# Performance work log

Hardware: AMD Instinct MI355X
Metric: run time of the kernel (lower is better)

The kernel has to match this reference:

```python
import math
import jax, jax.numpy as jnp
from jax import lax
import numpy as np

D_MODEL = 1024
BATCH = 16
SEQ = 2048
DEPTH = 2

CTX_LEN = 256
GRID_W = 64
BR_W = D_MODEL
HG_H = 8
HG_DK = BR_W // HG_H
HG_DV = BR_W // HG_H
GDN_H = 8
GDN_DK = BR_W // GDN_H
GDN_DV = BR_W // GDN_H
GDN_QKV = 2 * GDN_H * GDN_DK + GDN_H * GDN_DV
ML_H = 4
ML_DV = BR_W // ML_H
ML_DK = ML_DV // 2
HG_CHUNK = 32
CHUNK = 64
CONV_K = 3
EPS = 1e-6

IN_LAYOUT = (
    ("hg_q", HG_H * HG_DK), ("hg_i", HG_H * HG_DV),
    ("hg_fg_fwd", HG_H * HG_DK), ("hg_fg_bwd", HG_H * HG_DK), ("hg_z", HG_H * HG_DV),
    ("gdn_qkv", GDN_QKV), ("gdn_z", GDN_H * GDN_DV),
    ("gdn_beta_fwd", GDN_H), ("gdn_beta_bwd", GDN_H), ("gdn_a_fwd", GDN_H), ("gdn_a_bwd", GDN_H),
    ("ml_q", ML_H * ML_DK), ("ml_k", ML_H * ML_DK), ("ml_v", ML_H * ML_DV),
    ("ml_o", ML_H * ML_DV), ("ml_z", ML_H * ML_DV),
    ("ml_ig_fwd", ML_H), ("ml_ig_bwd", ML_H), ("ml_fg_fwd", ML_H), ("ml_fg_bwd", ML_H),
    ("gate_0", D_MODEL), ("gate_1", D_MODEL), ("gate_2", D_MODEL),
)
IN_NAMES = tuple(name for name, _ in IN_LAYOUT)
IN_OFFSETS = tuple(int(o) for o in np.cumsum([w for _, w in IN_LAYOUT])[:-1])
IN_DIM = int(sum(w for _, w in IN_LAYOUT))


F32 = jnp.float32


def rmsnorm(x, g):
    xf = x.astype(F32)
    y = xf * lax.rsqrt(jnp.mean(xf * xf, axis=-1, keepdims=True) + EPS)
    return (y * g.astype(F32)).astype(x.dtype)


def l2norm(a):
    return a * lax.rsqrt(jnp.sum(a * a, axis=-1, keepdims=True) + EPS)


def heads(a, n):
    B, T, _ = a.shape
    return a.reshape(B, T, n, -1).transpose(0, 2, 1, 3).astype(F32)


def gates(a):
    return jnp.swapaxes(a, 1, 2).astype(F32)


def head_norm(o, g):
    B, H, T, d = o.shape
    y = rmsnorm(o, g.reshape(H, 1, d))
    return y.transpose(0, 2, 1, 3).reshape(B, T, H * d)


def to_chunks(a, size):
    B, H, T = a.shape[:3]
    return jnp.moveaxis(a.reshape(B, H, T // size, size, *a.shape[3:]), 2, 0)


def from_chunks(a):
    a = jnp.moveaxis(a, 0, 2)
    B, H, n, C = a.shape[:4]
    return a.reshape(B, H, n * C, *a.shape[4:])


def adaln(cvec, w, b):
    m = jax.nn.silu(cvec) @ w + b
    return jnp.split(m, 3, axis=-1)


def conv_grid(a, w, rows):
    B, L, C = a.shape
    y = lax.conv_general_dilated(a.reshape(B, rows, GRID_W, C), w[:, :, None, :].astype(a.dtype),
                                 (1, 1), ((1, 1), (1, 1)),
                                 dimension_numbers=("NHWC", "HWIO", "NHWC"), feature_group_count=C)
    return y.reshape(B, L, C)


def conv_seq(a, w):
    C = a.shape[-1]
    return lax.conv_general_dilated(a, w[1][:, None, :].astype(a.dtype), (1,), ((1, 1),),
                                    dimension_numbers=("NWC", "WIO", "NWC"), feature_group_count=C)


def project(h, w_in, conv_w, rows):
    proj = h @ w_in
    p = dict(zip(IN_NAMES, jnp.split(proj, IN_OFFSETS, axis=-1)))
    qkv = p["gdn_qkv"]
    qkv = conv_grid(qkv, conv_w, rows) if rows is not None else conv_seq(qkv, conv_w)
    p["gdn_qkv"] = jax.nn.silu(qkv)
    return p


def bidir(scan_fn, ctx_fwd, lat_fwd, ctx_bwd, lat_bwd, state0):
    rev = lambda arrs: tuple(jnp.flip(a, axis=2) for a in arrs)
    o_cf, s_f = scan_fn(*ctx_fwd, state0)
    o_lf, _ = scan_fn(*lat_fwd, s_f)
    o_cb, s_b = scan_fn(*rev(ctx_bwd), state0)
    o_lb, _ = scan_fn(*rev(lat_bwd), s_b)
    return o_cf + jnp.flip(o_cb, axis=2), o_lf + jnp.flip(o_lb, axis=2)


def hgrn2_scan(q, k, v, logf, s0):
    causal = jnp.tril(jnp.ones((HG_CHUNK, HG_CHUNK), dtype=bool))[:, :, None]
    b = jnp.cumsum(to_chunks(logf, HG_CHUNK), axis=-2)

    def step(S, xs):
        qc, kc, vc, bc = xs
        o = jnp.einsum('bhtd,bhdv->bhtv', qc * jnp.exp(bc), S)
        dec = jnp.exp(jnp.where(causal, bc[:, :, :, None, :] - bc[:, :, None, :, :], -jnp.inf))
        att = jnp.einsum('bhtd,bhsd,bhtsd->bhts', qc, kc, dec)
        o = o + jnp.einsum('bhts,bhsv->bhtv', att, vc)
        b_end = bc[:, :, -1:, :]
        S = jnp.exp(b_end[:, :, 0, :, None]) * S + jnp.einsum('bhsd,bhsv->bhdv', kc * jnp.exp(b_end - bc), vc)
        return S, o

    S, o = lax.scan(step, s0, (to_chunks(q, HG_CHUNK), to_chunks(k, HG_CHUNK), to_chunks(v, HG_CHUNK), b))
    return from_chunks(o), S


def hgrn2_branch(p_ctx, p_lat, lb, onorm):
    lbh = lb.reshape(HG_H, 1, HG_DK)

    def stream(p):
        q, v = heads(p["hg_q"], HG_H), heads(p["hg_i"], HG_H)
        def direction(d):
            fx = heads(p["hg_fg_" + d], HG_H)
            logf = jnp.logaddexp(jnp.log(lbh), jnp.log1p(-lbh) + jax.nn.log_sigmoid(fx))
            k = (1.0 - lbh) * jax.nn.sigmoid(-fx)
            return (q, k, v, logf)
        return direction("fwd"), direction("bwd")

    (cf, cb), (lf, lbw) = stream(p_ctx), stream(p_lat)
    B = p_ctx["hg_q"].shape[0]
    s0 = jnp.zeros((B, HG_H, HG_DK, HG_DV), F32)
    o_c, o_l = bidir(hgrn2_scan, cf, lf, cb, lbw, s0)
    fin = lambda o, p: (head_norm(o, onorm) * jax.nn.silu(p["hg_z"].astype(F32))).astype(p["hg_z"].dtype)
    return fin(o_c, p_ctx), fin(o_l, p_lat)


def gdn_scan(q, k, v, beta, g, s0):
    q, k, v = to_chunks(q, CHUNK), to_chunks(k, CHUNK), to_chunks(v, CHUNK)
    beta, g = to_chunks(beta, CHUNK), to_chunks(g, CHUNK)
    G = jnp.cumsum(g, axis=-1)
    incl = jnp.tril(jnp.ones((CHUNK, CHUNK), dtype=bool))
    strict = jnp.tril(jnp.ones((CHUNK, CHUNK), dtype=bool), -1)
    L = jnp.exp(jnp.where(incl, G[..., :, None] - G[..., None, :], -jnp.inf))
    kb = k * beta[..., None]
    A = jnp.eye(CHUNK, dtype=F32) + jnp.where(strict, jnp.einsum('...td,...sd->...ts', kb, k) * L, 0.0)
    u = lax.linalg.triangular_solve(A, v * beta[..., None], left_side=True, lower=True, unit_diagonal=True)
    w = lax.linalg.triangular_solve(A, kb * jnp.exp(G)[..., None], left_side=True, lower=True, unit_diagonal=True)
    att = jnp.einsum('...td,...sd->...ts', q, k) * L
    qd = q * jnp.exp(G)[..., None]
    kd = k * jnp.exp(G[..., -1:] - G)[..., None]
    g_end = jnp.exp(G[..., -1])

    def step(S, xs):
        qd_c, kd_c, u_c, w_c, att_c, ge_c = xs
        v_new = u_c - jnp.einsum('bhtd,bhdv->bhtv', w_c, S)
        o = jnp.einsum('bhtd,bhdv->bhtv', qd_c, S) + jnp.einsum('bhts,bhsv->bhtv', att_c, v_new)
        S = ge_c[..., None, None] * S + jnp.einsum('bhsd,bhsv->bhdv', kd_c, v_new)
        return S, o

    S, o = lax.scan(step, s0, (qd, kd, u, w, att, g_end))
    return from_chunks(o), S


def gdn_branch(p_ctx, p_lat, a_log, dt_bias, onorm):
    qk_w = GDN_H * GDN_DK

    def stream(p):
        q, k, v = jnp.split(p["gdn_qkv"], [qk_w, 2 * qk_w], axis=-1)
        q = l2norm(heads(q, GDN_H)) * (GDN_DK ** -0.5)
        k = l2norm(heads(k, GDN_H))
        v = heads(v, GDN_H)
        def direction(d, i):
            beta = jax.nn.sigmoid(gates(p["gdn_beta_" + d]))
            g = -jnp.exp(a_log[i].astype(F32))[:, None] * jax.nn.softplus(
                gates(p["gdn_a_" + d]) + dt_bias[i].astype(F32)[:, None])
            return (q, k, v, beta, g)
        return direction("fwd", 0), direction("bwd", 1)

    (cf, cb), (lf, lbw) = stream(p_ctx), stream(p_lat)
    B = p_ctx["gdn_qkv"].shape[0]
    s0 = jnp.zeros((B, GDN_H, GDN_DK, GDN_DV), F32)
    o_c, o_l = bidir(gdn_scan, cf, lf, cb, lbw, s0)
    fin = lambda o, p: (head_norm(o, onorm) * jax.nn.silu(p["gdn_z"].astype(F32))).astype(p["gdn_z"].dtype)
    return fin(o_c, p_ctx), fin(o_l, p_lat)


def mlstm_scan(q, k, v, ig, lf, state0):
    q, k, v = to_chunks(q, CHUNK), to_chunks(k, CHUNK), to_chunks(v, CHUNK)
    ig, lf = to_chunks(ig, CHUNK), to_chunks(lf, CHUNK)
    incl = jnp.tril(jnp.ones((CHUNK, CHUNK), dtype=bool))
    F = jnp.cumsum(lf, axis=-1)
    D = jnp.where(incl, F[..., :, None] - F[..., None, :] + ig[..., None, :], -jnp.inf)
    D_max = jnp.max(D, axis=-1)
    qk = jnp.einsum('...td,...sd->...ts', q, k)
    F_end = F[..., -1]
    a = F_end[..., None] - F + ig
    a_max = jnp.max(a, axis=-1)

    def step(carry, xs):
        Cs, ns, ms = carry
        q_c, k_c, v_c, F_c, D_c, Dm_c, qk_c, a_c, am_c, Fe_c = xs
        inter = F_c + ms[..., None]
        mt = jnp.maximum(inter, Dm_c)
        wi = jnp.exp(inter - mt)
        P = jnp.exp(D_c - mt[..., None]) * qk_c
        num = wi[..., None] * jnp.einsum('bhtd,bhdv->bhtv', q_c, Cs) + jnp.einsum('bhts,bhsv->bhtv', P, v_c)
        den = wi * jnp.einsum('bhtd,bhd->bht', q_c, ns) + jnp.sum(P, axis=-1)
        h = num / jnp.maximum(jnp.abs(den), jnp.exp(-mt))[..., None]
        m_new = jnp.maximum(Fe_c + ms, am_c)
        ws = jnp.exp(a_c - m_new[..., None])
        dec = jnp.exp(Fe_c + ms - m_new)
        kw = k_c * ws[..., None]
        Cs = dec[..., None, None] * Cs + jnp.einsum('bhsd,bhsv->bhdv', kw, v_c)
        ns = dec[..., None] * ns + jnp.sum(kw, axis=-2)
        return (Cs, ns, m_new), h

    state, h = lax.scan(step, state0, (q, k, v, F, D, D_max, qk, a, a_max, F_end))
    return from_chunks(h), state


def mlstm_branch(p_ctx, p_lat, i_bias, f_bias, onorm):
    def stream(p):
        q = heads(p["ml_q"], ML_H) * (ML_DK ** -0.5)
        k, v = heads(p["ml_k"], ML_H), heads(p["ml_v"], ML_H)
        def direction(d, i):
            ig = gates(p["ml_ig_" + d]) + i_bias[i].astype(F32)[:, None]
            lf = jax.nn.log_sigmoid(gates(p["ml_fg_" + d]) + f_bias[i].astype(F32)[:, None])
            return (q, k, v, ig, lf)
        return direction("fwd", 0), direction("bwd", 1)

    (cf, cb), (lf, lbw) = stream(p_ctx), stream(p_lat)
    B = p_ctx["ml_q"].shape[0]
    s0 = (jnp.zeros((B, ML_H, ML_DK, ML_DV), F32), jnp.zeros((B, ML_H, ML_DK), F32), jnp.zeros((B, ML_H), F32))
    o_c, o_l = bidir(mlstm_scan, cf, lf, cb, lbw, s0)
    fin = lambda o, p: (head_norm(o, onorm) * jax.nn.sigmoid(p["ml_o"].astype(F32))
                        * jax.nn.silu(p["ml_z"].astype(F32))).astype(p["ml_z"].dtype)
    return fin(o_c, p_ctx), fin(o_l, p_lat)


def merge(branches, p, w_br, w_o):
    y = 0.0
# ... rest of the reference not shown
```

## Files before the change

### kernel.hip

```cpp
#include <hip/hip_runtime.h>
#include <hip/hip_bf16.h>
#include <hip/hip_cooperative_groups.h>
#include <cstdio>
namespace cg = cooperative_groups;

#define REP_PRE 1
#define REP_GIN 1
#define REP_SCAN 1
#define REP_MRG 1
#define REP_SYNC 0
#ifndef COOP
#define COOP 1
#endif

typedef unsigned short u16;
using bf16x8 = __attribute__((ext_vector_type(8))) short;
using f32x4 = __attribute__((ext_vector_type(4))) float;

constexpr int D = 1024;
constexpr int NB = 16;
constexpr int SEQ = 2048;
constexpr int CTX = 256;
constexpr int TPB = SEQ + CTX;
constexpr int GB = 4;
constexpr int NGRP = NB / GB;
constexpr int TG = GB * TPB;
constexpr int IN_DIM = 16432;
constexpr int NPAD = 16512;
constexpr int PLD = 16384;
constexpr int GLD = 64;
constexpr int TC = 32;
constexpr int C_HGQ = 0, C_HGI = 1024, C_HGF = 2048, C_HGZ = 4096;
constexpr int C_GQ = 5120, C_GK = 6144, C_GV = 7168, C_GZ = 8192;
constexpr int C_MQ = 9216, C_MK = 9728, C_MV = 10240, C_MO = 11264, C_MZ = 12288;
constexpr int C_GATE = 13312;

struct Params {
  const float *x, *c, *ctx, *c_ctx, *ada_w, *ada_b, *norm_g, *w_in, *hg_lb, *hg_onorm, *gdn_conv,
      *gdn_a_log, *gdn_dt_bias, *gdn_onorm, *ml_i_bias, *ml_f_bias, *ml_onorm, *w_branch, *w_out, *final_g;
  float* out;
  u16 *WinT, *WbrT, *WoT, *hbuf, *proj, *obuf;
  float *mod, *lb, *silc, *gates, *ctxs;
  unsigned* bar;
};

__device__ __forceinline__ u16 f2bf(float f) {
  unsigned u = __float_as_uint(f);
  u += 0x7fffu + ((u >> 16) & 1u);
  return (u16)(u >> 16);
}
__device__ __forceinline__ float bf2f(u16 h) { return __uint_as_float(((unsigned)h) << 16); }
__device__ __forceinline__ float sigmoidf_(float x) { return 1.f / (1.f + __expf(-x)); }
__device__ __forceinline__ float siluf_(float x) { return x / (1.f + __expf(-x)); }
__device__ __forceinline__ float softplusf_(float y) { return fmaxf(y, 0.f) + log1pf(__expf(-fabsf(y))); }
__device__ __forceinline__ float wave_sum(float v) {
#pragma unroll
  for (int o = 32; o >= 1; o >>= 1) v += __shfl_xor(v, o);
  return v;
}
__device__ __forceinline__ void unpack8(const uint4& u, float* f) {
  f[0] = __uint_as_float(u.x << 16); f[1] = __uint_as_float(u.x & 0xffff0000u);
  f[2] = __uint_as_float(u.y << 16); f[3] = __uint_as_float(u.y & 0xffff0000u);
  f[4] = __uint_as_float(u.z << 16); f[5] = __uint_as_float(u.z & 0xffff0000u);
  f[6] = __uint_as_float(u.w << 16); f[7] = __uint_as_float(u.w & 0xffff0000u);
}
__device__ __forceinline__ unsigned pack2(float a, float b) { return (unsigned)f2bf(a) | ((unsigned)f2bf(b) << 16); }

__device__ __forceinline__ int otid() { int t = threadIdx.x; asm volatile("" : "+v"(t)); return t; }
__device__ __forceinline__ int win_src_col(int np) {
  if (np < 9216) return np;
  if (np < 13312) return np + 32;
  if (np < 16384) return np + 48;
  if (np < 16416) return 9216 + (np - 16384);
  if (np < 16432) return 13344 + (np - 16416);
  return -1;
}

__device__ void ph_convert(const Params& p, int l, char* smem) {
  float (*tile)[65] = (float (*)[65])smem;
  const int tid = otid();
  for (int t = blockIdx.x; t < 5152; t += gridDim.x) {
    const float* src; long sld; u16* dst; int n0, k0, kind;
    if (t < 4128) { kind = 0; n0 = (t / 16) * 64; k0 = (t % 16) * 64; src = p.w_in + (long)l * D * IN_DIM; sld = IN_DIM; dst = p.WinT; }
    else if (t < 4896) { int u = t - 4128; int i = u / 256; u %= 256; kind = 1; n0 = (u / 16) * 64; k0 = (u % 16) * 64;
      src = p.w_branch + ((long)l * 3 + i) * D * D; sld = D; dst = p.WbrT + (long)i * D * D; }
    else { int u = t - 4896; kind = 1; n0 = (u / 16) * 64; k0 = (u % 16) * 64; src = p.w_out + (long)l * D * D; sld = D; dst = p.WoT; }
#pragma unroll 4
    for (int i = 0; i < 16; ++i) {
      int kk = (tid >> 6) + 4 * i, nn = tid & 63;
      int np = n0 + nn;
      int ns = kind == 0 ? win_src_col(np) : np;
      tile[kk][nn] = ns >= 0 ? src[(long)(k0 + kk) * sld + ns] : 0.f;
    }
    __syncthreads();
#pragma unroll 4
    for (int i = 0; i < 16; ++i) {
      int nn = (tid >> 6) + 4 * i, kk = tid & 63;
      dst[(long)(n0 + nn) * D + k0 + kk] = f2bf(tile[kk][nn]);
    }
    __syncthreads();
  }
}

__device__ void ph_prep_small(const Params& p) {
  int gt = blockIdx.x * blockDim.x + otid(), gs = gridDim.x * blockDim.x;
  for (int i = gt; i < 17 * D + 2 * D; i += gs) {
    if (i < 16 * D) p.silc[i] = siluf_(p.c[i]);
    else if (i < 17 * D) p.silc[i] = siluf_(p.c_ctx[i - 16 * D]);
    else {
      int j = i - 17 * D;
      if (j < D) p.lb[j] = 0.f;
      else { int ch = j - D; p.lb[j] = sigmoidf_(p.hg_lb[D + ch] - p.hg_lb[ch]); }
    }
  }
}

__device__ void ph_mod(const Params& p, char* smem) {
  float (*red)[17][64] = (float (*)[17][64])smem;
  const int tid = otid();
  const int kq = __builtin_amdgcn_readfirstlane(tid >> 6), cc = tid & 63;
  for (int u = blockIdx.x; u < 96; u += gridDim.x) {
    int l = u / 48, col = (u % 48) * 64 + cc;
    float acc[17];
#pragma unroll
    for (int r = 0; r < 17; ++r) acc[r] = 0.f;
    const float* w = p.ada_w + (long)l * D * 3072 + col;
    for (int k = kq * 256; k < kq * 256 + 256; ++k) {
      float wv = w[(long)k * 3072];
#pragma unroll
      for (int r = 0; r < 17; ++r) acc[r] += p.silc[r * D + k] * wv;
    }
#pragma unroll
    for (int r = 0; r < 17; ++r) red[kq][r][cc] = acc[r];
    __syncthreads();
    for (int i = tid; i < 17 * 64; i += 256) {
      int r = i / 64, c2 = i % 64;
      int colo = (u % 48) * 64 + c2;
      float s = red[0][r][c2] + red[1][r][c2] + red[2][r][c2] + red[3][r][c2] + p.ada_b[l * 3072 + colo];
      p.mod[((long)l * 17 + r) * 3072 + colo] = s;
    }
    __syncthreads();
  }
}

__device__ void ph_prenorm(const Params& p, int l, int g) {
  const int tid = otid();
  const int lane = tid & 63;
  const int gw = blockIdx.x * 4 + (tid >> 6), nw = gridDim.x * 4;
  for (int row = gw; row < TG; row += nw) {
    int bl = row / TPB, pp = row % TPB, b = g * GB + bl;
    const float* src; int mrow;
    if (pp < CTX) { src = (l == 0 ? p.ctx : p.ctxs) + ((long)b * CTX + pp) * D; mrow = 16; }
    else { src = (l == 0 ? p.x : p.out) + ((long)b * SEQ + (pp - CTX)) * D; mrow = b; }
    const float* md = p.mod + ((long)l * 17 + mrow) * 3072;
    float4 v[4]; float ss = 0.f;
#pragma unroll
    for (int i = 0; i < 4; ++i) {
      v[i] = ((const float4*)src)[lane + 64 * i];
      ss += v[i].x * v[i].x + v[i].y * v[i].y + v[i].z * v[i].z + v[i].w * v[i].w;
    }
    ss = wave_sum(ss);
    float rs = rsqrtf(ss * (1.f / D) + 1e-6f);
#pragma unroll
    for (int i = 0; i < 4; ++i) {
      int idx = (lane + 64 * i) * 4;
      float4 g4 = *(const float4*)(p.norm_g + l * D + idx);
      float4 sh = *(const float4*)(md + idx);
      float4 sc = *(const float4*)(md + D + idx);
      float h0 = v[i].x * rs * g4.x * (1.f + sc.x) + sh.x;
      float h1 = v[i].y * rs * g4.y * (1.f + sc.y) + sh.y;
      float h2 = v[i].z * rs * g4.z * (1.f + sc.z) + sh.z;
      float h3 = v[i].w * rs * g4.w * (1.f + sc.w) + sh.w;
      uint2 o; o.x = pack2(h0, h1); o.y = pack2(h2, h3);
      *(uint2*)(p.hbuf + (long)row * D + idx) = o;
    }
  }
}

template <int NF>
__device__ __forceinline__ void gemm_kloop(const u16* Ag, long lda, const u16* Bg, long ldb, int K, char* smem, f32x4 (&acc)[4][NF]) {
  const int tid = otid();
  const int wid = tid >> 6, lane = tid & 63, wr = wid >> 1, wc = wid & 1, fr = lane & 15, fq = lane >> 4;
  char* SA = smem; char* SB = smem + 8192;
  for (int t = 0; t < K / 32; ++t) {
#pragma unroll
    for (int i = 0; i < 2; ++i) {
      int b = tid * 16 + i * 4096, r = b / 64, c = (b % 64) / 2;
      __builtin_amdgcn_global_load_lds((const unsigned*)(Ag + (long)r * lda + t * 32 + c), (__attribute__((address_space(3))) unsigned*)(SA + b), 16, 0, 0);
      if (NF == 4 || i == 0)
        __builtin_amdgcn_global_load_lds((const unsigned*)(Bg + (long)r * ldb + t * 32 + c), (__attribute__((address_space(3))) unsigned*)(SB + b), 16, 0, 0);
    }
    asm volatile("s_waitcnt vmcnt(0)" ::: "memory");
    __syncthreads();
    bf16x8 At[4], Bl[NF];
#pragma unroll
    for (int m = 0; m < 4; ++m) At[m] = *(const bf16x8*)(SA + (wr * 64 + m * 16 + fr) * 64 + fq * 16);
#pragma unroll
    for (int n = 0; n < NF; ++n) Bl[n] = *(const bf16x8*)(SB + (wc * NF * 16 + n * 16 + fr) * 64 + fq * 16);
#pragma unroll
    for (int m = 0; m < 4; ++m)
#pragma unroll
      for (int n = 0; n < NF; ++n) acc[m][n] = __builtin_amdgcn_mfma_f32_16x16x32_bf16(At[m], Bl[n], acc[m][n], 0, 0, 0);
    __syncthreads();
  }
}

__device__ void ph_gemm_in(const Params& p, char* smem) {
  const int tid = otid();
  const int wid = tid >> 6, lane = tid & 63, wr = wid >> 1, wc = wid & 1, fr = lane & 15, fq = lane >> 4;
  for (int t = blockIdx.x; t < 72 * 129; t += gridDim.x) {
    int nt = t / 72, mt = t % 72;
    f32x4 acc[4][4];
#pragma unroll
    for (int m = 0; m < 4; ++m)
#pragma unroll
      for (int n = 0; n < 4; ++n) acc[m][n] = f32x4{0.f, 0.f, 0.f, 0.f};
    gemm_kloop<4>(p.hbuf + (long)mt * 128 * D, D, p.WinT + (long)nt * 128 * D, D, D, smem, acc);
    if (nt < 128) {
      u16* dbase; long dld; int cb;
      if (nt >= 40 && nt < 64) { dbase = p.obuf + (long)TG * 3072; dld = 3072; cb = (nt - 40) * 128; }
      else { dbase = p.proj; dld = PLD; cb = nt * 128; }
#pragma unroll
      for (int m = 0; m < 4; ++m)
#pragma unroll
        for (int n = 0; n < 4; ++n)
#pragma unroll
          for (int j = 0; j < 4; ++j) {
            int row = mt * 128 + wr * 64 + m * 16 + fq * 4 + j, col = cb + wc * 64 + n * 16 + fr;
            dbase[(long)row * dld + col] = f2bf(acc[m][n][j]);
          }
    } else if (wc == 0) {
#pragma unroll
      for (int m = 0; m < 4; ++m)
#pragma unroll
        for (int n = 0; n < 4; ++n)
#pragma unroll
          for (int j = 0; j < 4; ++j) {
            int row = mt * 128 + wr * 64 + m * 16 + fq * 4 + j, col = n * 16 + fr;
            p.gates[(long)row * GLD + col] = acc[m][n][j];
          }
    }
  }
}

__device__ void ph_conv(const Params& p, int l) {
  const int tid = otid();
  const int lane = tid & 63;
  const int gw = blockIdx.x * 4 + (tid >> 6), nw = gridDim.x * 4;
  const u16* stg = p.obuf + (long)TG * 3072;
  for (int task = gw; task < TG * 8; task += nw) {
    int row = task >> 3, h = task & 7;
    int bl = row / TPB, t = row % TPB;
    int part = lane >> 4, c8 = lane & 15;
    int chn = part * 1024 + h * 128 + c8 * 8;
    float val[8];
#pragma unroll
    for (int e = 0; e < 8; ++e) val[e] = 0.f;
    if (part < 3) {
      const float* cwb = p.gdn_conv + (long)l * 9 * 3072 + chn;
      if (t < CTX) {
#pragma unroll
        for (int jj = 0; jj < 3; ++jj) {
          int tt = t + jj - 1;
          if (tt >= 0 && tt < CTX) {
            uint4 raw = *(const uint4*)(stg + (long)(bl * TPB + tt) * 3072 + chn);
            float xv[8]; unpack8(raw, xv);
            float4 w0 = *(const float4*)(cwb + (3 + jj) * 3072), w1 = *(const float4*)(cwb + (3 + jj) * 3072 + 4);
            val[0] += xv[0] * w0.x; val[1] += xv[1] * w0.y; val[2] += xv[2] * w0.z; val[3] += xv[3] * w0.w;
            val[4] += xv[4] * w1.x; val[5] += xv[5] * w1.y; val[6] += xv[6] * w1.z; val[7] += xv[7] * w1.w;
          }
        }
      } else {
        int lt = t - CTX, rr0 = lt >> 6, cc0 = lt & 63;
#pragma unroll
        for (int ii = 0; ii < 3; ++ii) {
          int rr = rr0 + ii - 1;
          if (rr < 0 || rr >= 32) continue;
#pragma unroll
          for (int jj = 0; jj < 3; ++jj) {
            int cc = cc0 + jj - 1;
            if (cc < 0 || cc >= 64) continue;
            uint4 raw = *(const uint4*)(stg + (long)(bl * TPB + CTX + rr * 64 + cc) * 3072 + chn);
            float xv[8]; unpack8(raw, xv);
            float4 w0 = *(const float4*)(cwb + (ii * 3 + jj) * 3072), w1 = *(const float4*)(cwb + (ii * 3 + jj) * 3072 + 4);
            val[0] += xv[0] * w0.x; val[1] += xv[1] * w0.y; val[2] += xv[2] * w0.z; val[3] += xv[3] * w0.w;
            val[4] += xv[4] * w1.x; val[5] += xv[5] * w1.y; val[6] += xv[6] * w1.z; val[7] += xv[7] * w1.w;
          }
        }
      }
    }
    float ss = 0.f;
#pragma unroll
    for (int e = 0; e < 8; ++e) { val[e] = siluf_(val[e]); ss += val[e] * val[e]; }
    ss += __shfl_xor(ss, 1); ss += __shfl_xor(ss, 2); ss += __shfl_xor(ss, 4); ss += __shfl_xor(ss, 8);
    float scl = 1.f;
    if (part == 0) scl = rsqrtf(ss + 1e-6f) * 0.08838834764831845f;
    else if (part == 1) scl = rsqrtf(ss + 1e-6f);
    if (part < 3) {
      uint4 o;
      o.x = pack2(val[0] * scl, val[1] * scl); o.y = pack2(val[2] * scl, val[3] * scl);
      o.z = pack2(val[4] * scl, val[5] * scl); o.w = pack2(val[6] * scl, val[7] * scl);
      *(uint4*)(p.proj + (long)row * PLD + C_GQ + chn) = o;
    }
  }
}

struct ScanSmem {
  float q[TC][128];
  float k[TC][128];
  float f[TC][128];
  float v[TC][64];
  float sc[TC][4];
};

__device__ __forceinline__ int scan_row(int bl, int dir, int pos) {
  int t;
  if (pos < CTX) t = dir ? (CTX - 1 - pos) : pos;
  else { int u = pos - CTX; t = CTX + (dir ? (SEQ - 1 - u) : u); }
  return bl * TPB + t;
}

__device__ void scan_unit(const Params& p, int l, int g, int u, ScanSmem& sm) {
  const int tid = otid(), lane = tid & 63, w = tid >> 6;
  const int j = lane & 15, gq = lane >> 4;
  const int mixer = u / 128, r = u % 128;
  int bl, h, dir, vs;
  bl = r / 32;
  if (mixer < 2) { h = (r % 32) / 4; dir = (r % 4) / 2; vs = r % 2; }
  else { h = (r % 32) / 8; dir = (r % 8) / 4; vs = r % 4; }
  int cq, ck, cv, ocol;
  if (mixer == 0) { cq = C_HGQ + h * 128; ck = C_HGF + dir * 1024 + h * 128; cv = C_HGI + h * 128 + vs * 64; ocol = h * 128 + vs * 64; }
  else if (mixer == 1) { cq = C_GQ + h * 128; ck = C_GK + h * 128; cv = C_GV + h * 128 + vs * 64; ocol = 1024 + h * 128 + vs * 64; }
  else { cq = C_MQ + h * 128; ck = C_MK + h * 128; cv = C_MV + h * 256 + vs * 64; ocol = 2048 + h * 256 + vs * 64; }

  float S[32];
#pragma unroll
  for (int i = 0; i < 32; ++i) S[i] = 0.f;
  float n0 = 0.f, n1 = 0.f;
  float mstate = 0.f;
  float gA = 0.f, gDt = 0.f, ibias = 0.f, fbias = 0.f;
  if (mixer == 1) { gA = -__expf(p.gdn_a_log[l * 16 + dir * 8 + h]); gDt = p.gdn_dt_bias[l * 16 + dir * 8 + h]; }
  if (mixer == 2) { ibias = p.ml_i_bias[l * 8 + dir * 4 + h]; fbias = p.ml_f_bias[l * 8 + dir * 4 + h]; }

  __syncthreads();
  if (mixer == 1) {
    float* cw = &sm.f[0][0];
    for (int i = tid; i < 9 * 320; i += 256) {
      int tap = i / 320, lc = i % 320;
      int ch = lc < 128 ? (h * 128 + lc) : (lc < 256 ? (1024 + h * 128 + lc - 128) : (2048 + h * 128 + vs * 64 + lc - 256));
      cw[i] = p.gdn_conv[((long)l * 9 + tap) * 3072 + ch];
    }
    __syncthreads();
  }

  for (int ch0 = 0; ch0 < TPB / TC; ++ch0) {
    const int pos0 = ch0 * TC;
    const bool is_ctx = pos0 < CTX;
    __syncthreads();
    for (int idx = tid; idx < TC * 40; idx += 256) {
      int tok = idx / 40, cgp = idx % 40;
      int row = scan_row(bl, dir, pos0 + tok);
      int col, lc;
      if (cgp < 16) { col = cq + cgp * 8; lc = cgp * 8; }
      else if (cgp < 32) { col = ck + (cgp - 16) * 8; lc = 128 + (cgp - 16) * 8; }
      else { col = cv + (cgp - 32) * 8; lc = 256 + (cgp - 32) * 8; }
      float val[8];
      if (mixer != 1) {
        uint4 raw = *(const uint4*)(p.proj + (long)row * PLD + col);
        unpack8(raw, val);
      } else {
        const float* cw = &sm.f[0][0];
#pragma unroll
        for (int e = 0; e < 8; ++e) val[e] = 0.f;
        int t = row - bl * TPB;
        if (is_ctx) {
#pragma unroll
          for (int jj = 0; jj < 3; ++jj) {
            int tt = t + jj - 1;
            if (tt >= 0 && tt < CTX) {
              uint4 raw = *(const uint4*)(p.proj + (long)(bl * TPB + tt) * PLD + col);
              float xv[8]; unpack8(raw, xv);
              const float* wv = cw + (3 + jj) * 320 + lc;
#pragma unroll
              for (int e = 0; e < 8; ++e) val[e] += xv[e] * wv[e];
            }
          }
        } else {
          int lt = t - CTX, rr0 = lt >> 6, cc0 = lt & 63;
#pragma unroll
          for (int ii = 0; ii < 3; ++ii) {
            int rr = rr0 + ii - 1;
            if (rr < 0 || rr >= 32) continue;
#pragma unroll
// ... 459 lines not shown
      f32x4 acc[2];
      acc[0] = acc[1] = f32x4{0.f, 0.f, 0.f, 0.f};
      const u16* Qs = (mixer == 0) ? &sm.u.hg.QD[0][0] : &sm.QA[0][0];
#pragma unroll
      for (int kk = 0; kk < 4; ++kk) {
        bf16x8 a = ldf(Qs, 136, rt_o * 16 + fr, kk * 32 + fq * 8);
#pragma unroll
        for (int c = 0; c < 2; ++c) acc[c] = mfma16(a, ldf(&sm.ST[0][0], 136, (cp_o * 2 + c) * 16 + fr, kk * 32 + fq * 8), acc[c]);
      }
      float rs[4], fs[4];
#pragma unroll
      for (int j = 0; j < 4; ++j) {
        int t = rt_o * 16 + fq * 4 + j;
        if (mixer == 0) { rs[j] = 1.f; fs[j] = 1.f; }
        else if (mixer == 1) { rs[j] = __expf(sm.sc[t][0]); fs[j] = 1.f; }
        else { rs[j] = QS * __expf(mcar - sm.sc[t][2]); fs[j] = sm.sc[t][4]; }
      }
#pragma unroll
      for (int c = 0; c < 2; ++c)
#pragma unroll
        for (int j = 0; j < 4; ++j) acc[c][j] *= rs[j];
      {
        bf16x8 a = ldf(&sm.ATT[0][0], 40, rt_o * 16 + fr, fq * 8);
#pragma unroll
        for (int c = 0; c < 2; ++c) acc[c] = mfma16(a, ldf(&sm.XT[0][0], 40, (cp_o * 2 + c) * 16 + fr, fq * 8), acc[c]);
      }
#pragma unroll
      for (int j = 0; j < 4; ++j) {
        int t = rt_o * 16 + fq * 4 + j;
        int row = scan_row(bl, dir, pos0 + t);
        u16* dst = p.obuf + ((long)dir * TG + row) * 3072 + ocol;
#pragma unroll
        for (int c = 0; c < 2; ++c) dst[(cp_o * 2 + c) * 16 + fr] = f2bf(acc[c][j] * fs[j]);
      }
    }
    __syncthreads();
    {
      float dsc = 1.f;
      if (mixer == 1) dsc = __expf(sm.sc[31][0]);
      else if (mixer == 2) dsc = __expf(mcar - sm.sc[31][2]);
#pragma unroll
      for (int rt = 0; rt < 2; ++rt) {
        if (mixer == 0) {
          float4 d4 = *(const float4*)&sm.u.hg.dec[w * 32 + rt * 16 + fq * 4];
#pragma unroll
          for (int ct = 0; ct < 4; ++ct) { S[rt][ct][0] *= d4.x; S[rt][ct][1] *= d4.y; S[rt][ct][2] *= d4.z; S[rt][ct][3] *= d4.w; }
        } else {
#pragma unroll
          for (int ct = 0; ct < 4; ++ct) { S[rt][ct][0] *= dsc; S[rt][ct][1] *= dsc; S[rt][ct][2] *= dsc; S[rt][ct][3] *= dsc; }
        }
        bf16x8 a = ldf(&sm.KDT[0][0], 40, w * 32 + rt * 16 + fr, fq * 8);
#pragma unroll
        for (int ct = 0; ct < 4; ++ct) {
          S[rt][ct] = mfma16(a, ldf(&sm.XT[0][0], 40, ct * 16 + fr, fq * 8), S[rt][ct]);
          st4(&sm.ST[ct * 16 + fr][w * 32 + rt * 16 + fq * 4], S[rt][ct][0], S[rt][ct][1], S[rt][ct][2], S[rt][ct][3]);
        }
      }
      if (mixer == 2) {
        if (tid < 128) {
          float sum = 0.f;
#pragma unroll
          for (int e = 0; e < 32; ++e) sum += bf2f(sm.KDT[tid][e]);
          sm.u.ml.nvec[tid] = dsc * sm.u.ml.nvec[tid] + sum;
        }
        mcar = mnew;
      }
    }
    __syncthreads();
  }
}

#define MMA_MASK 7
__device__ void ph_scan(const Params& p, int l, int g, char* smem) {
  for (int u = blockIdx.x; u < 384; u += gridDim.x) {
    int mixer = u / 128;
#if MMA_MASK == 7
    scan_unit_mma(p, l, g, u, *(CSmem*)smem);
#else
    if ((MMA_MASK >> mixer) & 1) scan_unit_mma(p, l, g, u, *(CSmem*)smem);
    else scan_unit(p, l, g, u, *(ScanSmem*)smem);
#endif
  }
}

__device__ void ph_brfin(const Params& p, int l, int g) {
  const int tid = otid();
  const int lane = tid & 63;
  const int gw = blockIdx.x * 4 + (tid >> 6), nw = gridDim.x * 4;
  for (int wu = gw; wu < TG * 3; wu += nw) {
    int row = wu / 3, mixer = wu % 3;
    int pp = row % TPB;
    if (l == 1 && pp < CTX) continue;
    const u16* of = p.obuf + (long)row * 3072 + mixer * 1024 + lane * 16;
    const u16* ob = p.obuf + ((long)TG + row) * 3072 + mixer * 1024 + lane * 16;
    float o[16], t8[8];
    uint4 a0 = *(const uint4*)of, a1 = *(const uint4*)(of + 8), b0 = *(const uint4*)ob, b1 = *(const uint4*)(ob + 8);
    unpack8(a0, o); unpack8(a1, o + 8);
    unpack8(b0, t8);
#pragma unroll
    for (int e = 0; e < 8; ++e) o[e] += t8[e];
    unpack8(b1, t8);
#pragma unroll
    for (int e = 0; e < 8; ++e) o[8 + e] += t8[e];
    float ss = 0.f;
#pragma unroll
    for (int e = 0; e < 16; ++e) ss += o[e] * o[e];
    ss += __shfl_xor(ss, 1); ss += __shfl_xor(ss, 2); ss += __shfl_xor(ss, 4);
    float hd = 128.f;
    if (mixer == 2) { ss += __shfl_xor(ss, 8); hd = 256.f; }
    float rs = rsqrtf(ss / hd + 1e-6f);
    const float* on = (mixer == 0 ? p.hg_onorm : (mixer == 1 ? p.gdn_onorm : p.ml_onorm)) + l * D + lane * 16;
    int zc = mixer == 0 ? C_HGZ : (mixer == 1 ? C_GZ : C_MZ);
    const u16* zp = p.proj + (long)row * PLD + zc + lane * 16;
    float z[16];
    uint4 z0 = *(const uint4*)zp, z1 = *(const uint4*)(zp + 8);
    unpack8(z0, z); unpack8(z1, z + 8);
    float res[16];
#pragma unroll
    for (int e = 0; e < 16; ++e) res[e] = o[e] * rs * on[e] * siluf_(z[e]);
    if (mixer == 2) {
      const u16* gp = p.proj + (long)row * PLD + C_MO + lane * 16;
      uint4 g0 = *(const uint4*)gp, g1 = *(const uint4*)(gp + 8);
      unpack8(g0, z); unpack8(g1, z + 8);
#pragma unroll
      for (int e = 0; e < 16; ++e) res[e] *= sigmoidf_(z[e]);
    }
    uint4 w0, w1;
    w0.x = pack2(res[0], res[1]); w0.y = pack2(res[2], res[3]); w0.z = pack2(res[4], res[5]); w0.w = pack2(res[6], res[7]);
    w1.x = pack2(res[8], res[9]); w1.y = pack2(res[10], res[11]); w1.z = pack2(res[12], res[13]); w1.w = pack2(res[14], res[15]);
    u16* dst = p.obuf + (long)row * 3072 + mixer * 1024 + lane * 16;
    *(uint4*)dst = w0; *(uint4*)(dst + 8) = w1;
  }
}

__device__ void ph_gemm_merge(const Params& p, int l, char* smem) {
  const int tid = otid();
  const int wid = tid >> 6, lane = tid & 63, wr = wid >> 1, wc = wid & 1, fr = lane & 15, fq = lane >> 4;
  for (int t = blockIdx.x; t < 72 * 16; t += gridDim.x) {
    int nt = t / 72, mt = t % 72;
    if (l == 1 && (mt % 18) < 2) continue;
    f32x4 tot[4][2];
#pragma unroll
    for (int m = 0; m < 4; ++m)
#pragma unroll
      for (int n = 0; n < 2; ++n) tot[m][n] = f32x4{0.f, 0.f, 0.f, 0.f};
    for (int i = 0; i < 3; ++i) {
      f32x4 acc[4][2];
#pragma unroll
      for (int m = 0; m < 4; ++m)
#pragma unroll
        for (int n = 0; n < 2; ++n) acc[m][n] = f32x4{0.f, 0.f, 0.f, 0.f};
      gemm_kloop<2>(p.obuf + (long)mt * 128 * 3072 + i * 1024, 3072, p.WbrT + ((long)i * D + nt * 64) * D, D, D, smem, acc);
#pragma unroll
      for (int m = 0; m < 4; ++m)
#pragma unroll
        for (int n = 0; n < 2; ++n)
#pragma unroll
          for (int j = 0; j < 4; ++j) {
            int row = mt * 128 + wr * 64 + m * 16 + fq * 4 + j, col = nt * 64 + wc * 32 + n * 16 + fr;
            float gv = bf2f(p.proj[(long)row * PLD + C_GATE + i * 1024 + col]);
            tot[m][n][j] += sigmoidf_(gv) * acc[m][n][j];
          }
    }
#pragma unroll
    for (int m = 0; m < 4; ++m)
#pragma unroll
      for (int n = 0; n < 2; ++n)
#pragma unroll
        for (int j = 0; j < 4; ++j) {
          int row = mt * 128 + wr * 64 + m * 16 + fq * 4 + j, col = nt * 64 + wc * 32 + n * 16 + fr;
          p.hbuf[(long)row * D + col] = f2bf(tot[m][n][j]);
        }
  }
}

__device__ void ph_gemm_out(const Params& p, int l, int g, char* smem) {
  const int tid = otid();
  const int wid = tid >> 6, lane = tid & 63, wr = wid >> 1, wc = wid & 1, fr = lane & 15, fq = lane >> 4;
  for (int t = blockIdx.x; t < 72 * 8; t += gridDim.x) {
    int nt = t / 72, mt = t % 72;
    if (l == 1 && (mt % 18) < 2) continue;
    f32x4 acc[4][4];
#pragma unroll
    for (int m = 0; m < 4; ++m)
#pragma unroll
      for (int n = 0; n < 4; ++n) acc[m][n] = f32x4{0.f, 0.f, 0.f, 0.f};
    gemm_kloop<4>(p.hbuf + (long)mt * 128 * D, D, p.WoT + (long)nt * 128 * D, D, D, smem, acc);
#pragma unroll
    for (int m = 0; m < 4; ++m)
#pragma unroll
      for (int j = 0; j < 4; ++j) {
        int row = mt * 128 + wr * 64 + m * 16 + fq * 4 + j;
        int bl = row / TPB, pp = row % TPB, b = g * GB + bl;
        const float* src; float* dst; int mrow;
        if (pp < CTX) { src = p.ctx + ((long)b * CTX + pp) * D; dst = p.ctxs + ((long)b * CTX + pp) * D; mrow = 16; }
        else { long off = ((long)b * SEQ + (pp - CTX)) * D; src = (l == 0 ? p.x : p.out) + off; dst = p.out + off; mrow = b; }
        const float* gt = p.mod + ((long)l * 17 + mrow) * 3072 + 2048;
#pragma unroll
        for (int n = 0; n < 4; ++n) {
          int col = nt * 128 + wc * 64 + n * 16 + fr;
          dst[col] = src[col] + gt[col] * acc[m][n][j];
        }
      }
  }
}

__device__ void ph_final(const Params& p) {
  const int tid = otid();
  const int lane = tid & 63;
  const int gw = blockIdx.x * 4 + (tid >> 6), nw = gridDim.x * 4;
  for (int row = gw; row < NB * SEQ; row += nw) {
    float4* src = (float4*)(p.out + (long)row * D);
    float4 v[4]; float ss = 0.f;
#pragma unroll
    for (int i = 0; i < 4; ++i) {
      v[i] = src[lane + 64 * i];
      ss += v[i].x * v[i].x + v[i].y * v[i].y + v[i].z * v[i].z + v[i].w * v[i].w;
    }
    ss = wave_sum(ss);
    float rs = rsqrtf(ss * (1.f / D) + 1e-6f);
#pragma unroll
    for (int i = 0; i < 4; ++i) {
      float4 g4 = ((const float4*)p.final_g)[lane + 64 * i];
      float4 o; o.x = v[i].x * rs * g4.x; o.y = v[i].y * rs * g4.y; o.z = v[i].z * rs * g4.z; o.w = v[i].w * rs * g4.w;
      src[lane + 64 * i] = o;
    }
  }
}


#define XB_TMO      128
#define XB_XCNT(j)  (256  + 64 * (j))
#define XB_XSUB(j)  (1280 + 64 * (j))
#define XB_XGEN(j)  (2304 + 64 * (j))
#define XB_TOP      3328
#define XB_TOPGEN   3392
#define XCD_BAR_WORDS 3456
#define XB_SPIN_CAP (1u << 22)
#define LAS __attribute__((address_space(3)))
__device__ __forceinline__ unsigned xb_ld(unsigned* p) { return __hip_atomic_load(p, __ATOMIC_RELAXED, __HIP_MEMORY_SCOPE_AGENT); }
__device__ __forceinline__ unsigned xb_add(unsigned* p, unsigned v) { return __hip_atomic_fetch_add(p, v, __ATOMIC_RELAXED, __HIP_MEMORY_SCOPE_AGENT); }
__device__ __forceinline__ unsigned xb_xcc_id() { return (unsigned)__builtin_amdgcn_s_getreg((3 << 11) | 20) & 0xFu; }
#define XB_SPIN(cond, bar) do { unsigned _sp = 0; while (cond) { __builtin_amdgcn_s_sleep(1); \
    if ((++_sp & 255u) == 0u) { if (xb_ld(&(bar)[XB_TMO])) break; if (_sp > XB_SPIN_CAP) { atomicAdd(&(bar)[XB_TMO], 1u); break; } } } } while (0)
struct XcdBarrier { unsigned* bar; unsigned x; volatile LAS unsigned* st; };
__device__ __forceinline__ XcdBarrier xcd_barrier_post(unsigned* bar, volatile LAS unsigned* st) {
  XcdBarrier b; b.bar = bar; b.x = xb_xcc_id(); b.st = st;
  if (threadIdx.x == 0) (void)xb_add(&bar[XB_XCNT(b.x)], 1u);
  return b;
}
__device__ __forceinline__ void xcd_barrier_complete(unsigned* bar, unsigned x, unsigned& nloc, unsigned& nx) {
  const unsigned G = gridDim.x * gridDim.y * gridDim.z;
  unsigned sum, cnt, mine, sp = 0u;
  for (;;) {
    sum = 0u; cnt = 0u; mine = 0u;
#pragma unroll
    for (unsigned j = 0; j < 16; ++j) { const unsigned c = xb_ld(&bar[XB_XCNT(j)]); sum += c; cnt += (c > 0u) ? 1u : 0u; mine = (j == x) ? c : mine; }
    if (sum == G) break;
    __builtin_amdgcn_s_sleep(1);
    if ((++sp & 255u) == 0u) { if (xb_ld(&bar[XB_TMO])) break; if (sp > XB_SPIN_CAP) { atomicAdd(&bar[XB_TMO], 1u); break; } }
  }
  nloc = mine > 0u ? mine : 1u; nx = cnt > 0u ? cnt : 1u;
}
__device__ __forceinline__ void xcd_barrier(const XcdBarrier& b) {
  asm volatile("s_waitcnt vmcnt(0)" ::: "memory");
  __syncthreads();
  if (threadIdx.x == 0) {
    unsigned* bar = b.bar;
    __builtin_amdgcn_s_waitcnt(0);
    unsigned nloc = b.st[0], nx = b.st[1];
    if (nloc == 0u) { xcd_barrier_complete(bar, b.x, nloc, nx); b.st[0] = nloc; b.st[1] = nx; }
    const unsigned old = xb_add(&bar[XB_XSUB(b.x)], 1u);
    const unsigned gen = old / nloc;
    if (old + 1u == (gen + 1u) * nloc) {
      __builtin_amdgcn_fence(__ATOMIC_RELEASE, "agent");
      asm volatile("s_waitcnt vmcnt(0)" ::: "memory");
      const unsigned og = xb_add(&bar[XB_TOP], 1u);
      const unsigned tg = og / nx;
      if (og + 1u == (tg + 1u) * nx) xb_add(&bar[XB_TOPGEN], 1u);
      else XB_SPIN(xb_ld(&bar[XB_TOPGEN]) == tg, bar);
      __builtin_amdgcn_fence(__ATOMIC_ACQUIRE, "agent");
      xb_add(&bar[XB_XGEN(b.x)], 1u);
      asm volatile("s_waitcnt vmcnt(0)" ::: "memory");
    } else {
      XB_SPIN(xb_ld(&bar[XB_XGEN(b.x)]) == gen, bar);
      __builtin_amdgcn_fence(__ATOMIC_ACQUIRE, "agent");
      asm volatile("s_waitcnt vmcnt(0)" ::: "memory");
    }
  }
  __syncthreads();
}

constexpr int NSTEPS = 2 + 24 + 1 + 24 + 1;

__device__ void run_step(const Params& p, int step, char* smem) {
  if (step == 0) { ph_convert(p, 0, smem); ph_prep_small(p); return; }
  if (step == 1) { ph_mod(p, smem); return; }
  if (step == 26) { ph_convert(p, 1, smem); return; }
  if (step == NSTEPS - 1) { ph_final(p); return; }
  int l, s;
  if (step < 26) { l = 0; s = step - 2; } else { l = 1; s = step - 27; }
  int g = s / 6, k = s % 6;
  switch (k) {
    case 0: ph_prenorm(p, l, g); break;
    case 1: ph_gemm_in(p, smem); break;
    case 2: ph_scan(p, l, g, smem); break;
    case 3: ph_brfin(p, l, g); break;
    case 4: ph_gemm_merge(p, l, smem); break;
    case 5: ph_gemm_out(p, l, g, smem); break;
  }
}

#if !COOP
__global__ void __launch_bounds__(256, 2) k_step(Params p, int step) {
  __shared__ __attribute__((aligned(16))) char smem[sizeof(CSmem) > sizeof(ScanSmem) ? sizeof(CSmem) : sizeof(ScanSmem)];
  run_step(p, step, smem);
}
#else
__global__ void __launch_bounds__(256, 2) k_mega(Params p) {
  __shared__ __attribute__((aligned(16))) char smem[sizeof(CSmem) > sizeof(ScanSmem) ? sizeof(CSmem) : sizeof(ScanSmem)];
  __shared__ uint4 xb_words;
  cg::grid_group grid = cg::this_grid();
  if (threadIdx.x == 0) xb_words = make_uint4(0u, 0u, 0u, 0u);
  __syncthreads();
  XcdBarrier xb = xcd_barrier_post(p.bar, (volatile LAS unsigned*)&xb_words);
#define GSYNC() xcd_barrier(xb)
  ph_prep_small(p);
#pragma unroll 1
  for (int l = 0; l < 2; ++l) {
    ph_convert(p, l, smem);
    if (l == 0) { grid.sync(); ph_mod(p, smem); }
    GSYNC();
#pragma unroll 1
    for (int g = 0; g < NGRP; ++g) {
      ph_prenorm(p, l, g); GSYNC();
      ph_gemm_in(p, smem); GSYNC();
      ph_conv(p, l); GSYNC();
      ph_scan(p, l, g, smem); GSYNC();
      ph_brfin(p, l, g); GSYNC();
      ph_gemm_merge(p, l, smem); GSYNC();
      ph_gemm_out(p, l, g, smem); GSYNC();
    }
  }
  ph_final(p);
}
#endif

extern "C" void kernel_launch(void* const* d_in, const int* in_sizes, int n_in, void* d_out, int out_size, void* d_ws,
                              size_t ws_size, hipStream_t stream) {
  Params p{};
  p.x = (const float*)d_in[0]; p.c = (const float*)d_in[1]; p.ctx = (const float*)d_in[2]; p.c_ctx = (const float*)d_in[3];
  p.ada_w = (const float*)d_in[4]; p.ada_b = (const float*)d_in[5]; p.norm_g = (const float*)d_in[6]; p.w_in = (const float*)d_in[7];
  p.hg_lb = (const float*)d_in[8]; p.hg_onorm = (const float*)d_in[9]; p.gdn_conv = (const float*)d_in[10];
  p.gdn_a_log = (const float*)d_in[11]; p.gdn_dt_bias = (const float*)d_in[12]; p.gdn_onorm = (const float*)d_in[13];
  p.ml_i_bias = (const float*)d_in[14]; p.ml_f_bias = (const float*)d_in[15]; p.ml_onorm = (const float*)d_in[16];
  p.w_branch = (const float*)d_in[17]; p.w_out = (const float*)d_in[18]; p.final_g = (const float*)d_in[19];
// ... 42 lines not shown
```

Before: 13.48 ms.

## Double-buffer and swizzle GEMM LDS tiles, transpose MFMA outputs for vector stores

The shared GEMM k-loop now works on K=64 steps and double-buffers LDS, issuing the next tile's global-to-LDS loads before computing on the current one. It also XOR-swizzles LDS columns to avoid bank conflicts and removes one barrier per step. MFMA operands are swapped so each lane holds four consecutive columns, which lets the epilogues of the input, branch and output GEMMs use vectorised 8- and 16-byte stores and loads. bf16 packing switches to the hardware convert builtin. The cost is more LDS per block (at least 48KB for the NF=4 tiles, up from 16KB), which may lower occupancy or exceed what the caller allocated.

```diff
diff --git a/kernel.hip b/kernel.hip
--- a/kernel.hip
+++ b/kernel.hip
@@ -44,11 +44,13 @@
   unsigned* bar;
 };
 
-__device__ __forceinline__ u16 f2bf(float f) {
-  unsigned u = __float_as_uint(f);
-  u += 0x7fffu + ((u >> 16) & 1u);
-  return (u16)(u >> 16);
-}
+typedef __bf16 bf16v2 __attribute__((ext_vector_type(2)));
+typedef float f32v2 __attribute__((ext_vector_type(2)));
+__device__ __forceinline__ unsigned pack2(float a, float b) {
+  f32v2 v = {a, b};
+  return __builtin_bit_cast(unsigned, __builtin_convertvector(v, bf16v2));
+}
+__device__ __forceinline__ u16 f2bf(float f) { return (u16)(pack2(f, 0.f) & 0xffffu); }
 __device__ __forceinline__ float bf2f(u16 h) { return __uint_as_float(((unsigned)h) << 16); }
 __device__ __forceinline__ float sigmoidf_(float x) { return 1.f / (1.f + __expf(-x)); }
 __device__ __forceinline__ float siluf_(float x) { return x / (1.f + __expf(-x)); }
@@ -64,7 +66,6 @@
   f[4] = __uint_as_float(u.z << 16); f[5] = __uint_as_float(u.z & 0xffff0000u);
   f[6] = __uint_as_float(u.w << 16); f[7] = __uint_as_float(u.w & 0xffff0000u);
 }
-__device__ __forceinline__ unsigned pack2(float a, float b) { return (unsigned)f2bf(a) | ((unsigned)f2bf(b) << 16); }
 
 __device__ __forceinline__ int otid() { int t = threadIdx.x; asm volatile("" : "+v"(t)); return t; }
 __device__ __forceinline__ int win_src_col(int np) {
@@ -181,28 +182,45 @@
 __device__ __forceinline__ void gemm_kloop(const u16* Ag, long lda, const u16* Bg, long ldb, int K, char* smem, f32x4 (&acc)[4][NF]) {
   const int tid = otid();
   const int wid = tid >> 6, lane = tid & 63, wr = wid >> 1, wc = wid & 1, fr = lane & 15, fq = lane >> 4;
-  char* SA = smem; char* SB = smem + 8192;
-  for (int t = 0; t < K / 32; ++t) {
-#pragma unroll
-    for (int i = 0; i < 2; ++i) {
-      int b = tid * 16 + i * 4096, r = b / 64, c = (b % 64) / 2;
-      __builtin_amdgcn_global_load_lds((const unsigned*)(Ag + (long)r * lda + t * 32 + c), (__attribute__((address_space(3))) unsigned*)(SA + b), 16, 0, 0);
-      if (NF == 4 || i == 0)
-        __builtin_amdgcn_global_load_lds((const unsigned*)(Bg + (long)r * ldb + t * 32 + c), (__attribute__((address_space(3))) unsigned*)(SB + b), 16, 0, 0);
-    }
+  constexpr int ASZ = 128 * 128;
+  constexpr int BSZ = NF * 32 * 128;
+  const int lrow = tid >> 3, cs = tid & 7;
+  const int cg_ = cs ^ ((lrow >> 1) & 7);
+  const u16* Ap = Ag + (long)lrow * lda + cg_ * 8;
+  const u16* Bp = Bg + (long)lrow * ldb + cg_ * 8;
+  const int nt = K / 64;
+#define GK_ISSUE(T, S)                                                                                                   \
+  {                                                                                                                      \
+    char* _SA = smem + (S) * (ASZ + BSZ); char* _SB = _SA + ASZ;                                                         \
+    _Pragma("unroll") for (int _i = 0; _i < 4; ++_i)                                                                     \
+      __builtin_amdgcn_global_load_lds((const unsigned*)(Ap + (long)_i * 32 * lda + (T) * 64),                           \
+                                       (__attribute__((address_space(3))) unsigned*)(_SA + _i * 4096 + tid * 16), 16, 0, 0); \
+    _Pragma("unroll") for (int _i = 0; _i < NF; ++_i)                                                                    \
+      __builtin_amdgcn_global_load_lds((const unsigned*)(Bp + (long)_i * 32 * ldb + (T) * 64),                           \
+                                       (__attribute__((address_space(3))) unsigned*)(_SB + _i * 4096 + tid * 16), 16, 0, 0); \
+  }
+  GK_ISSUE(0, 0)
+  const int swz = (fr >> 1) & 7;
+  for (int t = 0; t < nt; ++t) {
     asm volatile("s_waitcnt vmcnt(0)" ::: "memory");
     __syncthreads();
-    bf16x8 At[4], Bl[NF];
-#pragma unroll
-    for (int m = 0; m < 4; ++m) At[m] = *(const bf16x8*)(SA + (wr * 64 + m * 16 + fr) * 64 + fq * 16);
-#pragma unroll
-    for (int n = 0; n < NF; ++n) Bl[n] = *(const bf16x8*)(SB + (wc * NF * 16 + n * 16 + fr) * 64 + fq * 16);
-#pragma unroll
-    for (int m = 0; m < 4; ++m)
-#pragma unroll
-      for (int n = 0; n < NF; ++n) acc[m][n] = __builtin_amdgcn_mfma_f32_16x16x32_bf16(At[m], Bl[n], acc[m][n], 0, 0, 0);
-    __syncthreads();
-  }
+    if (t + 1 < nt) GK_ISSUE(t + 1, (t + 1) & 1)
+    const char* SA = smem + (t & 1) * (ASZ + BSZ); const char* SB = SA + ASZ;
+#pragma unroll
+    for (int kk = 0; kk < 2; ++kk) {
+      bf16x8 At[4], Bl[NF];
+      const int co = ((kk * 4 + fq) ^ swz) * 16;
+#pragma unroll
+      for (int m = 0; m < 4; ++m) At[m] = *(const bf16x8*)(SA + (wr * 64 + m * 16 + fr) * 128 + co);
+#pragma unroll
+      for (int n = 0; n < NF; ++n) Bl[n] = *(const bf16x8*)(SB + (wc * NF * 16 + n * 16 + fr) * 128 + co);
+#pragma unroll
+      for (int m = 0; m < 4; ++m)
+#pragma unroll
+        for (int n = 0; n < NF; ++n) acc[m][n] = __builtin_amdgcn_mfma_f32_16x16x32_bf16(Bl[n], At[m], acc[m][n], 0, 0, 0);
+    }
+  }
+#undef GK_ISSUE
 }
 
 __device__ void ph_gemm_in(const Params& p, char* smem) {
@@ -221,24 +239,25 @@
       if (nt >= 40 && nt < 64) { dbase = p.obuf + (long)TG * 3072; dld = 3072; cb = (nt - 40) * 128; }
       else { dbase = p.proj; dld = PLD; cb = nt * 128; }
 #pragma unroll
-      for (int m = 0; m < 4; ++m)
-#pragma unroll
-        for (int n = 0; n < 4; ++n)
-#pragma unroll
-          for (int j = 0; j < 4; ++j) {
-            int row = mt * 128 + wr * 64 + m * 16 + fq * 4 + j, col = cb + wc * 64 + n * 16 + fr;
-            dbase[(long)row * dld + col] = f2bf(acc[m][n][j]);
-          }
+      for (int m = 0; m < 4; ++m) {
+        int row = mt * 128 + wr * 64 + m * 16 + fr;
+#pragma unroll
+        for (int n = 0; n < 4; ++n) {
+          int col = cb + wc * 64 + n * 16 + fq * 4;
+          uint2 o; o.x = pack2(acc[m][n][0], acc[m][n][1]); o.y = pack2(acc[m][n][2], acc[m][n][3]);
+          *(uint2*)(dbase + (long)row * dld + col) = o;
+        }
+      }
     } else if (wc == 0) {
 #pragma unroll
-      for (int m = 0; m < 4; ++m)
-#pragma unroll
-        for (int n = 0; n < 4; ++n)
-#pragma unroll
-          for (int j = 0; j < 4; ++j) {
-            int row = mt * 128 + wr * 64 + m * 16 + fq * 4 + j, col = n * 16 + fr;
-            p.gates[(long)row * GLD + col] = acc[m][n][j];
-          }
+      for (int m = 0; m < 4; ++m) {
+        int row = mt * 128 + wr * 64 + m * 16 + fr;
+#pragma unroll
+        for (int n = 0; n < 4; ++n) {
+          int col = n * 16 + fq * 4;
+          *(float4*)(p.gates + (long)row * GLD + col) = float4{acc[m][n][0], acc[m][n][1], acc[m][n][2], acc[m][n][3]};
+        }
+      }
     }
   }
 }
@@ -1004,25 +1023,29 @@
         for (int n = 0; n < 2; ++n) acc[m][n] = f32x4{0.f, 0.f, 0.f, 0.f};
       gemm_kloop<2>(p.obuf + (long)mt * 128 * 3072 + i * 1024, 3072, p.WbrT + ((long)i * D + nt * 64) * D, D, D, smem, acc);
 #pragma unroll
-      for (int m = 0; m < 4; ++m)
-#pragma unroll
-        for (int n = 0; n < 2; ++n)
-#pragma unroll
-          for (int j = 0; j < 4; ++j) {
-            int row = mt * 128 + wr * 64 + m * 16 + fq * 4 + j, col = nt * 64 + wc * 32 + n * 16 + fr;
-            float gv = bf2f(p.proj[(long)row * PLD + C_GATE + i * 1024 + col]);
-            tot[m][n][j] += sigmoidf_(gv) * acc[m][n][j];
-          }
-    }
-#pragma unroll
-    for (int m = 0; m < 4; ++m)
-#pragma unroll
-      for (int n = 0; n < 2; ++n)
-#pragma unroll
-        for (int j = 0; j < 4; ++j) {
-          int row = mt * 128 + wr * 64 + m * 16 + fq * 4 + j, col = nt * 64 + wc * 32 + n * 16 + fr;
-          p.hbuf[(long)row * D + col] = f2bf(tot[m][n][j]);
-        }
+      for (int m = 0; m < 4; ++m) {
+        int row = mt * 128 + wr * 64 + m * 16 + fr;
+#pragma unroll
+        for (int n = 0; n < 2; ++n) {
+          int col = nt * 64 + wc * 32 + n * 16 + fq * 4;
+          uint2 gr = *(const uint2*)(p.proj + (long)row * PLD + C_GATE + i * 1024 + col);
+          tot[m][n][0] += sigmoidf_(__uint_as_float(gr.x << 16)) * acc[m][n][0];
+          tot[m][n][1] += sigmoidf_(__uint_as_float(gr.x & 0xffff0000u)) * acc[m][n][1];
+          tot[m][n][2] += sigmoidf_(__uint_as_float(gr.y << 16)) * acc[m][n][2];
+          tot[m][n][3] += sigmoidf_(__uint_as_float(gr.y & 0xffff0000u)) * acc[m][n][3];
+        }
+      }
+    }
+#pragma unroll
+    for (int m = 0; m < 4; ++m) {
+      int row = mt * 128 + wr * 64 + m * 16 + fr;
+#pragma unroll
+      for (int n = 0; n < 2; ++n) {
+        int col = nt * 64 + wc * 32 + n * 16 + fq * 4;
+        uint2 o; o.x = pack2(tot[m][n][0], tot[m][n][1]); o.y = pack2(tot[m][n][2], tot[m][n][3]);
+        *(uint2*)(p.hbuf + (long)row * D + col) = o;
+      }
+    }
   }
 }
 
@@ -1039,21 +1062,23 @@
       for (int n = 0; n < 4; ++n) acc[m][n] = f32x4{0.f, 0.f, 0.f, 0.f};
     gemm_kloop<4>(p.hbuf + (long)mt * 128 * D, D, p.WoT + (long)nt * 128 * D, D, D, smem, acc);
 #pragma unroll
-    for (int m = 0; m < 4; ++m)
-#pragma unroll
-      for (int j = 0; j < 4; ++j) {
-        int row = mt * 128 + wr * 64 + m * 16 + fq * 4 + j;
-        int bl = row / TPB, pp = row % TPB, b = g * GB + bl;
-        const float* src; float* dst; int mrow;
-        if (pp < CTX) { src = p.ctx + ((long)b * CTX + pp) * D; dst = p.ctxs + ((long)b * CTX + pp) * D; mrow = 16; }
-        else { long off = ((long)b * SEQ + (pp - CTX)) * D; src = (l == 0 ? p.x : p.out) + off; dst = p.out + off; mrow = b; }
-        const float* gt = p.mod + ((long)l * 17 + mrow) * 3072 + 2048;
-#pragma unroll
-        for (int n = 0; n < 4; ++n) {
-          int col = nt * 128 + wc * 64 + n * 16 + fr;
-          dst[col] = src[col] + gt[col] * acc[m][n][j];
-        }
-      }
+    for (int m = 0; m < 4; ++m) {
+      int row = mt * 128 + wr * 64 + m * 16 + fr;
+      int bl = row / TPB, pp = row % TPB, b = g * GB + bl;
+      const float* src; float* dst; int mrow;
+      if (pp < CTX) { src = p.ctx + ((long)b * CTX + pp) * D; dst = p.ctxs + ((long)b * CTX + pp) * D; mrow = 16; }
+      else { long off = ((long)b * SEQ + (pp - CTX)) * D; src = (l == 0 ? p.x : p.out) + off; dst = p.out + off; mrow = b; }
+      const float* gt = p.mod + ((long)l * 17 + mrow) * 3072 + 2048;
+#pragma unroll
+      for (int n = 0; n < 4; ++n) {
+        int col = nt * 128 + wc * 64 + n * 16 + fq * 4;
+        float4 xv = *(const float4*)(src + col), gv = *(const float4*)(gt + col);
+        float4 o;
+        o.x = xv.x + gv.x * acc[m][n][0]; o.y = xv.y + gv.y * acc[m][n][1];
+        o.z = xv.z + gv.z * acc[m][n][2]; o.w = xv.w + gv.w * acc[m][n][3];
+        *(float4*)(dst + col) = o;
+      }
+    }
   }
 }
 
```

Result: faster. 12.25 ms (-9.2%).
